# Optimization experiments

Measured on AMD Instinct MI355X. Metric: run time of the kernel, lower is better.

## Reference

```python
"""Hybrid bidirectional encoder block (1 layer) with parallel gated token-mixer branches.

Inputs:  x (BATCH, SEQ, D_MODEL) float32 plus per-layer parameters stacked on a leading DEPTH axis.
Output:  (BATCH, SEQ, D_MODEL) = final RMSNorm of the residual stream.

Per layer:
  h = RMSNorm(x)
  one combined input projection of h -> columns partitioned into
     mixer A (grid GQA): q (8 heads), k, v (2 kv heads), SiLU gate path (1024)
     mixer B (dilated sliding-window attention): q, k, v for 3 head groups of 4 heads,
              SiLU gate path (512)
     two per-channel merge-gate logits (D_MODEL each, one per branch)
  A: per-head RMS-normalised q/k, 2-D axial rotary (row/col of a GRID_W-wide grid),
     bidirectional dense attention swept in 128-query blocks.
  B: partial rotary (theta 5e5, first quarter of head dims); each head group g uses a
     (window, dilation) pair and attends to keys at offsets 0, +-d, +-2d, ... +-window/2
     (keys gathered by stride); group outputs per head slot are combined with weights
     proportional to their softmax denominators.
  each branch output * SiLU(gate path) -> branch projection to D_MODEL
  merged = sigmoid(gA) * branchA + sigmoid(gB) * branchB -> output projection -> residual add
"""
import jax, jax.numpy as jnp
from jax import lax
import numpy as np

D_MODEL = 2048
BATCH = 4
SEQ = 2048
DEPTH = 1

HEAD_DIM = 128
GRID_W = 64
NORM_EPS = 1e-6
Q_BLOCK = 128

A_Q_HEADS = 8
A_KV_HEADS = 2
A_WIDTH = A_Q_HEADS * HEAD_DIM
A_KV_WIDTH = A_KV_HEADS * HEAD_DIM
AXIAL_THETA = 10000.0

B_PATTERNS = ((128, 1), (512, 4), (2048, 16))
B_GROUPS = len(B_PATTERNS)
B_HEADS_PER_GROUP = 4
B_WIDTH = B_HEADS_PER_GROUP * HEAD_DIM
PARTIAL_ROPE_DIM = HEAD_DIM // 4
ROPE_THETA = 500000.0

IN_SIZES = (A_WIDTH, A_KV_WIDTH, A_KV_WIDTH, A_WIDTH,
            B_GROUPS * B_WIDTH, B_GROUPS * B_WIDTH, B_GROUPS * B_WIDTH, B_WIDTH,
            D_MODEL, D_MODEL)
IN_COLS = sum(IN_SIZES)


def rms_norm(x, g):
    xf = x.astype(jnp.float32)
    y = xf * lax.rsqrt(jnp.mean(xf * xf, axis=-1, keepdims=True) + NORM_EPS)
    return (y * g.astype(jnp.float32)).astype(x.dtype)


def rope_angles(pos, dim, theta):
    expo = jnp.arange(0, dim, 2, dtype=jnp.float32) / dim
    inv_freq = 1.0 / jnp.power(jnp.asarray(theta, jnp.float32), expo)
    ang = pos.astype(jnp.float32)[:, None] * inv_freq[None, :]
    return jnp.cos(ang), jnp.sin(ang)


def apply_rotary(x, cos, sin):
    x1, x2 = jnp.split(x, 2, axis=-1)
    c = cos[None, :, None, :].astype(x.dtype)
    s = sin[None, :, None, :].astype(x.dtype)
    return jnp.concatenate([x1 * c - x2 * s, x1 * s + x2 * c], axis=-1)


def axial_rotary(x, row_id, col_id):
    half = HEAD_DIM // 2
    cr, sr = rope_angles(row_id, half, AXIAL_THETA)
    cc, sc = rope_angles(col_id, half, AXIAL_THETA)
    return jnp.concatenate([apply_rotary(x[..., :half], cr, sr),
                            apply_rotary(x[..., half:], cc, sc)], axis=-1)


def partial_rotary(x, pos):
    c, s = rope_angles(pos, PARTIAL_ROPE_DIM, ROPE_THETA)
    return jnp.concatenate([apply_rotary(x[..., :PARTIAL_ROPE_DIM], c, s),
                            x[..., PARTIAL_ROPE_DIM:]], axis=-1)


def grid_gqa_attention(q, k, v):
    B, S, Hq, D = q.shape
    G = Hq // A_KV_HEADS
    nb = S // Q_BLOCK
    scale = D ** -0.5
    qb = q.reshape(B, nb, Q_BLOCK, A_KV_HEADS, G, D).transpose(1, 0, 2, 3, 4, 5)

    def block(q_blk):
        s = jnp.einsum('bqhgd,bkhd->bhgqk', q_blk, k).astype(jnp.float32) * scale
        p = jax.nn.softmax(s, axis=-1).astype(v.dtype)
        return jnp.einsum('bhgqk,bkhd->bqhgd', p, v)

    o = lax.map(block, qb)
    return o.transpose(1, 0, 2, 3, 4, 5).reshape(B, S, Hq * D)


def dilated_band_attention(q, k, v, dilation, half):
    """Keys at offsets k*dilation, |k| <= half, around each query (self included).
    q/k/v (B,S,H,D) -> output (B,S,H,D), log-denominator (B,S,H) float32."""
    B, S, H, D = q.shape
    L = S // dilation
    C = half
    nblk = -(-L // C)
    Lp = nblk * C
    scale = D ** -0.5

    def by_stride(t):
        return t.reshape(B, L, dilation, H, D).transpose(0, 2, 1, 3, 4)

    qr, kr, vr = by_stride(q), by_stride(k), by_stride(v)
    qr = jnp.pad(qr, ((0, 0), (0, 0), (0, Lp - L), (0, 0), (0, 0)))
    kv_pad = ((0, 0), (0, 0), (C, Lp - L + C), (0, 0), (0, 0))
    kp = jnp.pad(kr, kv_pad).reshape(B, dilation, nblk + 2, C, H, D)
    vp = jnp.pad(vr, kv_pad).reshape(B, dilation, nblk + 2, C, H, D)

    def band(t):
        return jnp.concatenate([t[:, :, :-2], t[:, :, 1:-1], t[:, :, 2:]], axis=3)

    kband, vband = band(kp), band(vp)
    qb = qr.reshape(B, dilation, nblk, C, H, D)

    qi = jnp.arange(C)[:, None]
    kj = jnp.arange(3 * C)[None, :]
    rel = kj - C - qi
    kpos = jnp.arange(nblk)[:, None, None] * C + kj[None] - C
    valid = (jnp.abs(rel) <= half)[None] & (kpos >= 0) & (kpos < L)

    s = jnp.einsum('brnqhe,brnkhe->brnhqk', qb, kband).astype(jnp.float32) * scale
    s = jnp.where(valid[None, None, :, None], s, -1e30)
    m = jnp.max(s, axis=-1, keepdims=True)
    p = jnp.exp(s - m)
    l = jnp.sum(p, axis=-1)
    o = jnp.einsum('brnhqk,brnkhe->brnqhe', p.astype(v.dtype), vband)
    o = o / l.transpose(0, 1, 2, 4, 3)[..., None].astype(o.dtype)
    lse = (m[..., 0] + jnp.log(l)).transpose(0, 1, 2, 4, 3)

    o = o.reshape(B, dilation, Lp, H, D)[:, :, :L].transpose(0, 2, 1, 3, 4).reshape(B, S, H, D)
    lse = lse.reshape(B, dilation, Lp, H)[:, :, :L].transpose(0, 2, 1, 3).reshape(B, S, H)
    return o, lse


def setup_inputs(seed: int = 0) -> dict:
    key = jax.random.key(seed)
    ks = jax.random.split(key, 10)
    f32 = jnp.float32
    x = jax.random.normal(ks[0], (BATCH, SEQ, D_MODEL), f32)
    norm_gain = 1.0 + 0.02 * jax.random.normal(ks[1], (DEPTH, D_MODEL), f32)
    w_in = jax.random.normal(ks[2], (DEPTH, D_MODEL, IN_COLS), f32) * D_MODEL ** -0.5
    q_norm_gain = 1.0 + 0.02 * jax.random.normal(ks[3], (DEPTH, HEAD_DIM), f32)
    k_norm_gain = 1.0 + 0.02 * jax.random.normal(ks[4], (DEPTH, HEAD_DIM), f32)
    merge_gate_bias = 0.01 * jax.random.normal(ks[5], (DEPTH, 2, D_MODEL), f32)
    w_branch_a = jax.random.normal(ks[6], (DEPTH, A_WIDTH, D_MODEL), f32) * A_WIDTH ** -0.5
    w_branch_b = jax.random.normal(ks[7], (DEPTH, B_WIDTH, D_MODEL), f32) * B_WIDTH ** -0.5
    w_out = jax.random.normal(ks[8], (DEPTH, D_MODEL, D_MODEL), f32) * D_MODEL ** -0.5
    final_norm_gain = 1.0 + 0.02 * jax.random.normal(ks[9], (D_MODEL,), f32)
    return {"x": x, "norm_gain": norm_gain, "w_in": w_in, "q_norm_gain": q_norm_gain,
            "k_norm_gain": k_norm_gain, "merge_gate_bias": merge_gate_bias,
            "w_branch_a": w_branch_a, "w_branch_b": w_branch_b, "w_out": w_out,
            "final_norm_gain": final_norm_gain}


def reference(x, norm_gain, w_in, q_norm_gain, k_norm_gain, merge_gate_bias,
              w_branch_a, w_branch_b, w_out, final_norm_gain):
    B, S, _ = x.shape
    rows = S // GRID_W
    row_grid, col_grid = jnp.meshgrid(jnp.arange(rows, dtype=jnp.int32),
                                      jnp.arange(GRID_W, dtype=jnp.int32), indexing='ij')
    row_id, col_id = row_grid.reshape(-1), col_grid.reshape(-1)
    pos = jnp.arange(S, dtype=jnp.int32)
    split_at = [int(c) for c in np.cumsum(IN_SIZES)[:-1]]

    for l in range(DEPTH):
        h = rms_norm(x, norm_gain[l])
        proj = jnp.einsum('bsd,dc->bsc', h, w_in[l])
        qa, ka, va, ga, qb, kb, vb, gb, za, zb = jnp.split(proj, split_at, axis=-1)

        qa = axial_rotary(rms_norm(qa.reshape(B, S, A_Q_HEADS, HEAD_DIM), q_norm_gain[l]), row_id, col_id)
        ka = axial_rotary(rms_norm(ka.reshape(B, S, A_KV_HEADS, HEAD_DIM), k_norm_gain[l]), row_id, col_id)
        va = va.reshape(B, S, A_KV_HEADS, HEAD_DIM)
        ya = grid_gqa_attention(qa, ka, va) * jax.nn.silu(ga)
        pa = jnp.einsum('bsc,cd->bsd', ya, w_branch_a[l])

        nh = B_GROUPS * B_HEADS_PER_GROUP
        qb = partial_rotary(qb.reshape(B, S, nh, HEAD_DIM), pos).reshape(B, S, B_GROUPS, B_HEADS_PER_GROUP, HEAD_DIM)
        kb = partial_rotary(kb.reshape(B, S, nh, HEAD_DIM), pos).reshape(B, S, B_GROUPS, B_HEADS_PER_GROUP, HEAD_DIM)
        vb = vb.reshape(B, S, B_GROUPS, B_HEADS_PER_GROUP, HEAD_DIM)
        outs, lses = [], []
        for g, (window, dilation) in enumerate(B_PATTERNS):
            o_g, lse_g = dilated_band_attention(qb[:, :, g], kb[:, :, g], vb[:, :, g],
                                                dilation, window // (2 * dilation))
            outs.append(o_g)
            lses.append(lse_g)
        wts = jax.nn.softmax(jnp.stack(lses, axis=0), axis=0)
        ob = jnp.sum(wts[..., None].astype(x.dtype) * jnp.stack(outs, axis=0), axis=0)
        yb = ob.reshape(B, S, B_WIDTH) * jax.nn.silu(gb)
        pb = jnp.einsum('bsc,cd->bsd', yb, w_branch_b[l])

        merged = (jax.nn.sigmoid(za + merge_gate_bias[l, 0]) * pa
                  + jax.nn.sigmoid(zb + merge_gate_bias[l, 1]) * pb)
        x = x + jnp.einsum('bsd,de->bse', merged, w_out[l])

    return rms_norm(x, final_norm_gain)
```

## Files before the change

kernel.hip:

```cpp
#include <hip/hip_runtime.h>
#include <cstdio>
#include <cstdint>
#include <cmath>
__device__ __forceinline__ int fresh_lane() { int l; asm volatile("v_mbcnt_lo_u32_b32 %0, -1, 0\n\tv_mbcnt_hi_u32_b32 %0, -1, %0" : "=v"(l)); return l; }
namespace pg8 {
#define PG8_LAS __attribute__((address_space(3)))
typedef unsigned short bf16_t;
typedef short bf16x8 __attribute__((ext_vector_type(8)));
typedef float f32x4 __attribute__((ext_vector_type(4)));
typedef unsigned u32x4 __attribute__((ext_vector_type(4)));
typedef int v4i_t __attribute__((ext_vector_type(4)));
constexpr int BM = 256, BK = 64, HALF = 128, HTB = HALF * BK * 2  , STAGE_BYTES = 8 * HTB, NXCD = 8;

__host__ __device__ __forceinline__ int lds_byte(int r, int c) { const int st = (r >> 4) * 2 + (c >> 5), rr = r & 15, cc = c & 31, ob = rr * 64 + cc * 2; return st * 1024 + (ob ^ (((ob >> 9) & 1) << 5)); }
__host__ __device__ __forceinline__ void stage_rc(int b, int& R, int& C) { const int st = b / 1024, sb = b % 1024, swz = sb ^ (((sb >> 9) & 1) << 5); R = (st >> 1) * 16 + swz / 64; C = (st & 1) * 32 + (swz % 64) / 2; }
__host__ __device__ __forceinline__ int perm32(int rho) { const int n = rho >> 4, i = rho & 15; return 8 * (i >> 2) + 4 * n + (i & 3); }

struct Unit { int pm, pn; };
struct Gemm { const bf16_t* A; const bf16_t* Bt; int M, N, K; };

struct StaticOrder {
    int nM, nN, nwg, G, c, WGM;
    __host__ __device__ void init(int M, int N, int G_, int c_, int wgm = 4) { nM = M / BM; nN = N / BM; nwg = nM * nN; G = G_; c = c_; WGM = wgm; }
    __host__ __device__ bool next(int i, Unit& u) const { const long L = (long)i * G + c; if (L >= nwg) return false; unit_of((int)L, u); return true; }
    __host__ __device__ bool unit_of(int L, Unit& u) const {
        int wgid = L; { const int q = nwg / NXCD, r = nwg % NXCD, xcd = wgid % NXCD, off = wgid / NXCD; wgid = (xcd < r ? xcd * (q + 1) : r * (q + 1) + (xcd - r) * q) + off; }
        const int nig = WGM * nN, gid = wgid / nig, fm = gid * WGM, gsz = (nM - fm) < WGM ? (nM - fm) : WGM;
        u.pm = fm + ((wgid % nig) % gsz); u.pn = (wgid % nig) / gsz; return true;
    }
    __device__ __forceinline__ void a_ready(const Unit&) const {}
    __device__ __forceinline__ void done(const Unit&) const {}
};


typedef float f32x2_cv __attribute__((ext_vector_type(2))); typedef __bf16 bf16x2_cv __attribute__((ext_vector_type(2)));
__device__ __forceinline__ unsigned cvt_pk_bf16(float lo, float hi) { const f32x2_cv v = {lo, hi}; return __builtin_bit_cast(unsigned, __builtin_convertvector(v, bf16x2_cv)); }
typedef float f32x2 __attribute__((ext_vector_type(2)));

template <bool F8> struct EpiIn {
    static constexpr bool PERM = false, AFTER_DRAIN = false, FP8 = F8, INIT_ACC = false; static constexpr int HOOK_T = -1;
    bf16_t* O; int ldc; const float* cosa; const float* sina; const float* cosp; const float* sinp; const float* qg; const float* kg; const float* bias; bf16_t* SA; bf16_t* SB; PG8_LAS float* red; float eps; float sc;
    __device__ __forceinline__ static unsigned long long pk4(const f32x4 v) { return (unsigned long long)cvt_pk_bf16(v[0], v[1]) | ((unsigned long long)cvt_pk_bf16(v[2], v[3]) << 32); }
    __device__ __forceinline__ void operator()(const f32x4 (&acc)[2][2][4][2], const Unit& u, int wr, int wc, int fr_, int fq_) const {
        (void)fr_; (void)fq_; const int ln_ = fresh_lane(), fr = ln_ & 15, fq = ln_ >> 4;
        const int pn = F8 ? (u.pn < 14 ? u.pn : u.pn + 16) : u.pn + 14; const int row0 = u.pm * BM + wr * 64 + fr;
        if (pn < 5) {
#pragma unroll
            for (int ai = 0; ai < 2; ++ai)
#pragma unroll
                for (int m = 0; m < 4; ++m)
#pragma unroll
                    for (int bj = 0; bj < 2; ++bj) { const f32x4 v0 = (acc[ai][bj][m][0] * sc), v1 = (acc[ai][bj][m][1] * sc);
                        float ss = (v0[0] * v0[0] + v0[1] * v0[1]) + (v0[2] * v0[2] + v0[3] * v0[3]) + (v1[0] * v1[0] + v1[1] * v1[1]) + (v1[2] * v1[2] + v1[3] * v1[3]);
                        ss += __shfl_xor(ss, 16); ss += __shfl_xor(ss, 32);
                        if (fq == 0) red[(ai * HALF + wr * 64 + m * 16 + fr) * 8 + bj * 4 + wc] = ss; }
            asm volatile("s_waitcnt lgkmcnt(0)" ::: "memory"); __builtin_amdgcn_s_barrier(); asm volatile("" ::: "memory");
            const int half = wc >> 1, i0 = 16 * (wc & 1) + 4 * fq;
            const float* g = (pn < 4) ? qg : kg;
            const f32x4 g0 = *(const f32x4*)(g + 64 * half + i0), g1 = *(const f32x4*)(g + 64 * half + 32 + i0);
#pragma unroll
            for (int ai = 0; ai < 2; ++ai)
#pragma unroll
                for (int m = 0; m < 4; ++m) { const int row = row0 + ai * HALF + m * 16, sq = row & 2047, pos = half ? (sq & 63) : (sq >> 6);
                    const f32x4 c = *(const f32x4*)(cosa + pos * 32 + i0), sn = *(const f32x4*)(sina + pos * 32 + i0);
#pragma unroll
                    for (int bj = 0; bj < 2; ++bj) { const f32x4 pr = *(const PG8_LAS f32x4*)(red + (ai * HALF + wr * 64 + m * 16 + fr) * 8 + bj * 4);
                        const float rs = rsqrtf(((pr[0] + pr[1]) + (pr[2] + pr[3])) * (1.f / 128.f) + eps);
                        const f32x4 y0 = (acc[ai][bj][m][0] * sc) * rs * g0, y1 = (acc[ai][bj][m][1] * sc) * rs * g1;
                        const f32x4 lo = y0 * c - y1 * sn, hi = y0 * sn + y1 * c;
                        bf16_t* p = O + (size_t)row * ldc + pn * BM + bj * HALF + 64 * half + i0;
                        *(unsigned long long*)p = pk4(lo); *(unsigned long long*)(p + 32) = pk4(hi); } }
        } else if (pn >= 10 && pn < 22 && wc == 0) {
            const int i0 = 4 * fq;
#pragma unroll
            for (int ai = 0; ai < 2; ++ai)
#pragma unroll
                for (int m = 0; m < 4; ++m) { const int row = row0 + ai * HALF + m * 16, sq = row & 2047;
                    const f32x4 c = *(const f32x4*)(cosp + sq * 16 + i0), sn = *(const f32x4*)(sinp + sq * 16 + i0);
#pragma unroll
                    for (int bj = 0; bj < 2; ++bj) { const f32x4 y0 = (acc[ai][bj][m][0] * sc), y1 = (acc[ai][bj][m][1] * sc);
                        const f32x4 lo = y0 * c - y1 * sn, hi = y0 * sn + y1 * c;
                        bf16_t* p = O + (size_t)row * ldc + pn * BM + bj * HALF + i0;
                        *(unsigned long long*)p = pk4(lo); *(unsigned long long*)(p + 16) = pk4(hi); } }
        } else if (pn >= 30) {
            const int which = pn >= 38 ? 1 : 0, pnz = pn - (which ? 38 : 30);
            const float* bs = bias + which * 2048 + pnz * BM + wc * 32 + 8 * fq;
            bf16_t* dst = (which ? SB : SA) + ((((size_t)(u.pm * 8 + pnz) * 8 + (wr * 4 + wc)) * 16) * 64 + (fq * 16 + fr)) * 8;
#pragma unroll
            for (int bj = 0; bj < 2; ++bj) { const f32x4 b0 = *(const f32x4*)(bs + bj * HALF), b1 = *(const f32x4*)(bs + bj * HALF + 4);
#pragma unroll
                for (int ai = 0; ai < 2; ++ai)
#pragma unroll
                    for (int m = 0; m < 4; ++m) { const f32x4 v0 = (acc[ai][bj][m][0] * sc) + b0, v1 = (acc[ai][bj][m][1] * sc) + b1; float sg[8];
#pragma unroll
                        for (int e = 0; e < 4; ++e) { sg[e] = __builtin_amdgcn_rcpf(1.f + __builtin_amdgcn_exp2f(v0[e] * -1.4426950408889634f)); sg[4 + e] = __builtin_amdgcn_rcpf(1.f + __builtin_amdgcn_exp2f(v1[e] * -1.4426950408889634f)); }
                        u32x4 w; w.x = cvt_pk_bf16(sg[0], sg[1]); w.y = cvt_pk_bf16(sg[2], sg[3]); w.z = cvt_pk_bf16(sg[4], sg[5]); w.w = cvt_pk_bf16(sg[6], sg[7]);
                        __builtin_nontemporal_store(w, (u32x4*)(dst + (ai * 8 + bj * 4 + m) * 512)); } }
        } else {
            const bool act = (pn >= 6 && pn < 10) || pn == 28 || pn == 29;
            const int col0 = pn * BM + wc * 32 + 8 * fq;
#pragma unroll
            for (int ai = 0; ai < 2; ++ai)
#pragma unroll
                for (int m = 0; m < 4; ++m) { bf16_t* rowp = O + (size_t)(row0 + ai * HALF + m * 16) * ldc + col0;
#pragma unroll
                    for (int bj = 0; bj < 2; ++bj) { f32x4 v0 = (acc[ai][bj][m][0] * sc), v1 = (acc[ai][bj][m][1] * sc);
                        if (act) {
#pragma unroll
                            for (int e = 0; e < 4; ++e) { v0[e] = v0[e] * __builtin_amdgcn_rcpf(1.f + __builtin_amdgcn_exp2f(v0[e] * -1.4426950408889634f)); v1[e] = v1[e] * __builtin_amdgcn_rcpf(1.f + __builtin_amdgcn_exp2f(v1[e] * -1.4426950408889634f)); } }
                        u32x4 w; w.x = cvt_pk_bf16(v0[0], v0[1]); w.y = cvt_pk_bf16(v0[2], v0[3]); w.z = cvt_pk_bf16(v1[0], v1[1]); w.w = cvt_pk_bf16(v1[2], v1[3]);
                        *(u32x4*)(rowp + bj * HALF) = w; } }
        }
    }
};
struct EpiMerge2 {
    static constexpr bool PERM = false, AFTER_DRAIN = false, FP8 = false; static constexpr int HOOK_T = 16; static constexpr bool INIT_ACC = false;
    const bf16_t* SA; const bf16_t* SB; bf16_t* O; int ldc;
    __device__ __forceinline__ void mid(f32x4 (&acc)[2][2][4][2], const Unit& u, int wr, int wc, int fr, int fq) const {
        int lane = fq * 16 + fr; asm volatile("" : "+v"(lane));
        const size_t base = ((((size_t)(u.pm * 8 + u.pn) * 8 + (wr * 4 + wc)) * 16) * 64 + lane) * 8;
#pragma unroll
        for (int f = 0; f < 16; ++f) { const int ai = f >> 3, bj = (f >> 2) & 1, m = f & 3;
            const u32x4 a = __builtin_nontemporal_load((const u32x4*)(SA + base + f * 512)), b = *(const u32x4*)(SB + base + f * 512);
            f32x4 r0, r1;
#pragma unroll
            for (int e = 0; e < 4; ++e) { const float q_lo = __uint_as_float(a[e] << 16) * __builtin_amdgcn_rcpf(__uint_as_float(b[e] << 16)), q_hi = __uint_as_float(a[e] & 0xffff0000u) * __builtin_amdgcn_rcpf(__uint_as_float(b[e] & 0xffff0000u));
                if (e < 2) { r0[2 * e] = q_lo; r0[2 * e + 1] = q_hi; } else { r1[2 * e - 4] = q_lo; r1[2 * e - 3] = q_hi; } }
            acc[ai][bj][m][0] *= r0; acc[ai][bj][m][1] *= r1; }
    }
    __device__ __forceinline__ void operator()(const f32x4 (&acc)[2][2][4][2], const Unit& u, int wr, int wc, int fr_, int fq_) const {
        (void)fr_; (void)fq_; const int ln_ = fresh_lane(), fr = ln_ & 15, fq = ln_ >> 4;
        const int lane = fq * 16 + fr, row0 = u.pm * BM + wr * 64 + fr, col0 = u.pn * BM + wc * 32 + 8 * fq;
        const size_t base = ((((size_t)(u.pm * 8 + u.pn) * 8 + (wr * 4 + wc)) * 16) * 64 + lane) * 8;
        bf16_t* Oq = O; asm volatile("" : "+s"(Oq));
        const __amdgpu_buffer_rsrc_t rsO = __builtin_amdgcn_make_buffer_rsrc((void*)Oq, 0, 8192 * 2048 * 2, 0x00020000);
#pragma unroll
        for (int f = 0; f < 16; ++f) { const int ai = f >> 3, bj = (f >> 2) & 1, m = f & 3;
            const u32x4 b = __builtin_nontemporal_load((const u32x4*)(SB + base + f * 512));
            const f32x4 v0 = acc[ai][bj][m][0], v1 = acc[ai][bj][m][1];
            u32x4 w; w.x = cvt_pk_bf16(v0[0] * __uint_as_float(b[0] << 16), v0[1] * __uint_as_float(b[0] & 0xffff0000u)); w.y = cvt_pk_bf16(v0[2] * __uint_as_float(b[1] << 16), v0[3] * __uint_as_float(b[1] & 0xffff0000u));
            w.z = cvt_pk_bf16(v1[0] * __uint_as_float(b[2] << 16), v1[1] * __uint_as_float(b[2] & 0xffff0000u)); w.w = cvt_pk_bf16(v1[2] * __uint_as_float(b[3] << 16), v1[3] * __uint_as_float(b[3] & 0xffff0000u));
            __builtin_amdgcn_raw_buffer_store_b128(w, rsO, (int)(((size_t)(row0 + ai * HALF + m * 16) * ldc + col0 + bj * HALF) * 2), 0, 16); }
    }
};
struct EpiResidNorm {
    static constexpr bool PERM = false, AFTER_DRAIN = true, FP8 = false, INIT_ACC = true; static constexpr int HOOK_T = -1;
    const float* base; float* out; int ldc; const float* gain; float* xb; unsigned* cnt; int ntn; float eps;
    __device__ __forceinline__ void init(f32x4 (&acc)[2][2][4][2], const Unit& u, int wr, int wc, int fr, int fq) const {
        const int row0 = u.pm * BM + wr * 64 + fr, col0 = u.pn * BM + wc * 32 + 4 * fq;
#pragma unroll
        for (int ai = 0; ai < 2; ++ai)
#pragma unroll
            for (int m = 0; m < 4; ++m) { const size_t off = (size_t)(row0 + ai * HALF + m * 16) * ldc + col0;
#pragma unroll
                for (int bj = 0; bj < 2; ++bj)
#pragma unroll
                    for (int n = 0; n < 2; ++n) acc[ai][bj][m][n] = __builtin_nontemporal_load((const f32x4*)(base + off + bj * HALF + n * 16)); }
    }
    __device__ __forceinline__ void fused(f32x4 (&acc)[2][2][4][2], const Unit& u, int wr, int wc, int fr_, int fq_, PG8_LAS unsigned char* lds, int wid, int lane) const {
        (void)fr_; (void)fq_; const int ln_ = fresh_lane(), fr = ln_ & 15, fq = ln_ >> 4;
        PG8_LAS float* Pp = (PG8_LAS float*)lds;
        PG8_LAS float* Sr = (PG8_LAS float*)(lds + 4096);
        const int row0 = u.pm * BM + wr * 64 + fr, col0 = u.pn * BM + wc * 32 + 4 * fq;
#pragma unroll
        for (int ai = 0; ai < 2; ++ai)
#pragma unroll
            for (int m = 0; m < 4; ++m) { float ss = 0.f;
#pragma unroll
                for (int bj = 0; bj < 2; ++bj)
#pragma unroll
                    for (int n = 0; n < 2; ++n) { const f32x4 o = acc[ai][bj][m][n];
                        ss += (o[0] * o[0] + o[1] * o[1]) + (o[2] * o[2] + o[3] * o[3]); }
                ss += __shfl_xor(ss, 16); ss += __shfl_xor(ss, 32);
                if (fq == 0) Pp[(ai * HALF + wr * 64 + m * 16 + fr) * 4 + wc] = ss; }
        asm volatile("s_waitcnt lgkmcnt(0)" ::: "memory"); __builtin_amdgcn_s_barrier(); asm volatile("" ::: "memory");
        const int tid = wid * 64 + lane;
        if (tid < 256) { const f32x4 p = *(const PG8_LAS f32x4*)(Pp + tid * 4);
            __hip_atomic_store(xb + (size_t)(u.pm * BM + tid) * 8 + u.pn, (p[0] + p[1]) + (p[2] + p[3]), __ATOMIC_RELAXED, __HIP_MEMORY_SCOPE_AGENT); }
        asm volatile("s_waitcnt vmcnt(0)" ::: "memory"); __builtin_amdgcn_s_barrier(); asm volatile("" ::: "memory");
        if (tid == 0) __hip_atomic_fetch_add(cnt + 64 * u.pm, 1u, __ATOMIC_RELAXED, __HIP_MEMORY_SCOPE_AGENT);
        if (wid == 0) { unsigned spins = 0;
            while ((unsigned)__builtin_amdgcn_readfirstlane(__hip_atomic_load(cnt + 64 * u.pm, __ATOMIC_RELAXED, __HIP_MEMORY_SCOPE_AGENT)) < (unsigned)ntn) { __builtin_amdgcn_s_sleep(2); if (++spins > (1u << 22)) break; }
            __builtin_amdgcn_fence(__ATOMIC_ACQUIRE, "agent"); }
        asm volatile("s_waitcnt vmcnt(0) lgkmcnt(0)" ::: "memory"); __builtin_amdgcn_s_barrier(); asm volatile("" ::: "memory");
        if (tid < 256) { const float* slot = xb + (size_t)(u.pm * BM + tid) * 8; float tot = 0.f;
#pragma unroll
            for (int t = 0; t < 8; ++t) tot += __hip_atomic_load(slot + t, __ATOMIC_RELAXED, __HIP_MEMORY_SCOPE_AGENT);
            Sr[tid] = rsqrtf(tot * (1.0f / 2048.0f) + eps); }
        asm volatile("s_waitcnt lgkmcnt(0)" ::: "memory"); __builtin_amdgcn_s_barrier(); asm volatile("" ::: "memory");
#pragma unroll
        for (int bj = 0; bj < 2; ++bj)
#pragma unroll
            for (int n = 0; n < 2; ++n) { const f32x4 g = *(const f32x4*)(gain + col0 + bj * HALF + n * 16);
#pragma unroll
                for (int ai = 0; ai < 2; ++ai)
#pragma unroll
                    for (int m = 0; m < 4; ++m) { const int rl = ai * HALF + wr * 64 + m * 16 + fr; const float rs = Sr[rl];
                        __builtin_nontemporal_store(acc[ai][bj][m][n] * rs * g, (f32x4*)(out + (size_t)(u.pm * BM + rl) * ldc + col0 + bj * HALF + n * 16)); } }
    }
};

template <class Epi, class Sched, bool ALIGN_EPI = false, bool SP2 = false>
__device__ __forceinline__ void gemm_phase(PG8_LAS unsigned char* lds, const Gemm g, const Sched& S, const Epi& E, const int wave_) {
    const int wid = wave_, lane = fresh_lane(), tid = wid * 64 + lane, wr = wid >> 2, wc = wid & 3, fr = lane & 15, fq = lane >> 4;
    const int K = g.K, nt = K / BK;
    unsigned voffA[2], voffB[2];
#pragma unroll
    for (int i = 0; i < 2; ++i) { int R, C; stage_rc(tid * 16 + i * 8192, R, C); const int Rb = Epi::PERM ? ((R & ~31) + perm32(R & 31)) : R;
        voffA[i] = (unsigned)(R * K + C) * 2u; voffB[i] = (unsigned)(Rb * K + C) * 2u; }
    const unsigned kstep = (unsigned)(BK * 2);
    const unsigned hstep = (unsigned)HALF * (unsigned)K * 2u;
    const unsigned tstep = 2u * hstep;
    const __amdgpu_buffer_rsrc_t rs_voffA = __builtin_amdgcn_make_buffer_rsrc((void*)g.A, 0, (int)((unsigned)g.M * (unsigned)K * 2u), 0x00020000);
    const __amdgpu_buffer_rsrc_t rs_voffB = __builtin_amdgcn_make_buffer_rsrc((void*)g.Bt, 0, (int)((unsigned)g.N * (unsigned)K * 2u), 0x00020000);
    const unsigned ldsw = (unsigned)wid * 1024u;
    const int aoff = lds_byte(wr * 64 + fr, fq * 8), boff = lds_byte(wc * 32 + fr, fq * 8);
#define PG8_SA(b, h) (((b) * 2 + (h)) * HTB)
#define PG8_SB(b, h) ((4 + (b) * 2 + (h)) * HTB)
#define PG8_STAGE(bufoff, goff, voff) do { _Pragma("unroll") for (int _i = 0; _i < 2; ++_i) \
        __builtin_amdgcn_raw_ptr_buffer_load_lds(rs_##voff, (PG8_LAS void*)(lds + (bufoff) + ldsw + _i * 8192), 16, (int)(voff)[_i], (int)(goff), 0, 0); } while (0)
#define PG8_LDA(dst, b, h) do { _Pragma("unroll") for (int m = 0; m < 4; ++m) _Pragma("unroll") for (int k = 0; k < 2; ++k) dst[m][k] = *(const PG8_LAS bf16x8*)(lds + PG8_SA(b, h) + aoff + m * 2048 + k * 1024); } while (0)
#define PG8_LDB(dst, b, h) do { _Pragma("unroll") for (int n = 0; n < 2; ++n) _Pragma("unroll") for (int k = 0; k < 2; ++k) dst[n][k] = *(const PG8_LAS bf16x8*)(lds + PG8_SB(b, h) + boff + n * 2048 + k * 1024); } while (0)
#define PG8_CAT(x, y) __builtin_shufflevector(__builtin_bit_cast(v4i_t, x), __builtin_bit_cast(v4i_t, y), 0, 1, 2, 3, 4, 5, 6, 7)
#define PG8_MMA(ai, bj, At, Bt) do { __builtin_amdgcn_s_setprio(1); _Pragma("unroll") for (int m = 0; m < 4; ++m) _Pragma("unroll") for (int n = 0; n < 2; ++n) { \
        if constexpr (Epi::FP8) acc[ai][bj][m][n] = __builtin_amdgcn_mfma_scale_f32_16x16x128_f8f6f4(PG8_CAT(Bt[n][0], Bt[n][1]), PG8_CAT(At[m][0], At[m][1]), acc[ai][bj][m][n], 0, 0, 0, 0x7f7f7f7f, 0, 0x7f7f7f7f); \
        else { _Pragma("unroll") for (int k = 0; k < 2; ++k) acc[ai][bj][m][n] = __builtin_amdgcn_mfma_f32_16x16x32_bf16(Bt[n][k], At[m][k], acc[ai][bj][m][n], 0, 0, 0); } } \
        __builtin_amdgcn_s_setprio(0); } while (0)
#define PG8_WAIT_V(n) asm volatile("s_waitcnt vmcnt(" #n ")" ::: "memory")
#define PG8_WAIT_L(n) asm volatile("s_waitcnt lgkmcnt(" #n ")" ::: "memory")
#define PG8_BAR __builtin_amdgcn_s_barrier()
#define PG8_SCHED __builtin_amdgcn_sched_barrier(0)
    Unit cur, nxt; int ui = 0;
    if (!S.next(0, cur)) return;
    f32x4 acc[2][2][4][2];
    if constexpr (Epi::INIT_ACC) E.init(acc, cur, wr, wc, fr, fq);
    else {
#pragma unroll
    for (int a = 0; a < 2; ++a)
#pragma unroll
        for (int b = 0; b < 2; ++b)
#pragma unroll
            for (int m = 0; m < 4; ++m)
#pragma unroll
                for (int n = 0; n < 2; ++n) acc[a][b][m][n] = (f32x4){0.f, 0.f, 0.f, 0.f};
    }
    bf16x8 At[4][2], B0[2][2], B1[2][2];
    unsigned cA = (unsigned)cur.pm * tstep, cB = (unsigned)cur.pn * tstep;
    S.a_ready(cur);
    if constexpr (SP2) {
        PG8_STAGE(PG8_SB(0, 0), cB, voffB); PG8_STAGE(PG8_SB(0, 1), cB + hstep, voffB); PG8_STAGE(PG8_SA(0, 0), cA, voffA); PG8_STAGE(PG8_SA(0, 1), cA + hstep, voffA);
        if (wr == 1) PG8_BAR;
        PG8_WAIT_V(2); PG8_BAR;
        PG8_STAGE(PG8_SB(1, 0), cB + kstep, voffB); PG8_STAGE(PG8_SA(1, 0), cA + kstep, voffA); PG8_STAGE(PG8_SB(1, 1), cB + hstep + kstep, voffB);
        PG8_WAIT_V(6); PG8_BAR;
    } else {
        PG8_STAGE(PG8_SB(0, 0), cB, voffB); PG8_STAGE(PG8_SA(0, 0), cA, voffA); PG8_STAGE(PG8_SB(0, 1), cB + hstep, voffB); PG8_STAGE(PG8_SA(0, 1), cA + hstep, voffA);
        if (wr == 1) PG8_BAR;
        PG8_WAIT_V(4); PG8_BAR;
        PG8_STAGE(PG8_SB(1, 0), cB + kstep, voffB); PG8_STAGE(PG8_SA(1, 0), cA + kstep, voffA); PG8_STAGE(PG8_SB(1, 1), cB + hstep + kstep, voffB);
        PG8_WAIT_V(6); PG8_BAR;
    }
    for (;;) {
        const bool has_next = S.next(ui + 1, nxt);
        const unsigned nA = has_next ? (unsigned)nxt.pm * tstep : cA, nB = has_next ? (unsigned)nxt.pn * tstep : cB;
        for (int t = 0; t < nt; t += 2) {
            if constexpr (Epi::HOOK_T >= 0) { if (t == Epi::HOOK_T) E.mid(acc, cur, wr, wc, fr, fq); }
            const bool last = (t == nt - 2);
            const unsigned a1 = cA + (unsigned)(t + 1) * kstep;
            const unsigned a2 = last ? nA : cA + (unsigned)(t + 2) * kstep, b2 = last ? nB : cB + (unsigned)(t + 2) * kstep;
            const unsigned a3 = a2 + kstep, b3 = b2 + kstep;
            if (last && has_next) S.a_ready(nxt);
            if constexpr (SP2) {
            PG8_LDB(B0, 0, 0); PG8_LDB(B1, 0, 1); PG8_SCHED; PG8_LDA(At, 0, 0); PG8_STAGE(PG8_SA(1, 1), a1 + hstep, voffA);
            PG8_WAIT_V(8); PG8_WAIT_L(0); PG8_BAR; PG8_MMA(0, 0, At, B0); PG8_MMA(0, 1, At, B1); PG8_BAR; PG8_SCHED;
            PG8_LDA(At, 0, 1); PG8_STAGE(PG8_SB(0, 0), b2, voffB); PG8_STAGE(PG8_SB(0, 1), b2 + hstep, voffB); PG8_STAGE(PG8_SA(0, 0), a2, voffA);
            PG8_WAIT_V(8); PG8_WAIT_L(0); PG8_BAR; PG8_MMA(1, 0, At, B0); PG8_MMA(1, 1, At, B1); PG8_BAR; PG8_SCHED;
            PG8_LDB(B0, 1, 0); PG8_LDB(B1, 1, 1); PG8_SCHED; PG8_LDA(At, 1, 0); PG8_STAGE(PG8_SA(0, 1), a2 + hstep, voffA);
            PG8_WAIT_V(8); PG8_WAIT_L(0); PG8_BAR; PG8_MMA(0, 0, At, B0); PG8_MMA(0, 1, At, B1); PG8_BAR; PG8_SCHED;
            PG8_LDA(At, 1, 1); PG8_STAGE(PG8_SB(1, 0), b3, voffB); PG8_STAGE(PG8_SB(1, 1), b3 + hstep, voffB); PG8_STAGE(PG8_SA(1, 0), a3, voffA);
// ... 192 lines not shown
  __syncthreads();
  { float* stg = (float*)(lds + wid * 16384);
#pragma unroll
    for (int r = 0; r < 16; ++r) { const int orow = crow(r, hi);
#pragma unroll
      for (int d0 = 0; d0 < 4; ++d0) stg[orow * 128 + d0 * 32 + r32] = o[d0][r] * rli[r]; }
    asm volatile("s_waitcnt lgkmcnt(0)" ::: "memory");
    const int ch = lane & 15, rb = lane >> 4;
    const bf16* Gw = Gb + (long)(wid * QBLK + rb) * LDQ + ch * 8; const int yoff = ((wid * QBLK + rb) * LDY + ch * 8) * 2;
    bf16* Yq = Yb; asm volatile("" : "+s"(Yq));
    const __amdgpu_buffer_rsrc_t rsY = __builtin_amdgcn_make_buffer_rsrc((void*)Yq, 0, 0x40000000, 0x00020000);
    u32x4 gq[8];
#pragma unroll
    for (int i = 0; i < 8; ++i) gq[i] = *(const u32x4*)(Gw + (long)(4 * i) * LDQ);
#pragma unroll
    for (int i = 0; i < 8; ++i) { const float* sp = stg + (4 * i + rb) * 128 + ch * 8;
      const f32x4_ a = *(const f32x4_*)sp, b = *(const f32x4_*)(sp + 4); u32x4 w;
      w[0] = cvtpk(a[0] * __uint_as_float(gq[i][0] << 16), a[1] * __uint_as_float(gq[i][0] & 0xffff0000u));
      w[1] = cvtpk(a[2] * __uint_as_float(gq[i][1] << 16), a[3] * __uint_as_float(gq[i][1] & 0xffff0000u));
      w[2] = cvtpk(b[0] * __uint_as_float(gq[i][2] << 16), b[1] * __uint_as_float(gq[i][2] & 0xffff0000u));
      w[3] = cvtpk(b[2] * __uint_as_float(gq[i][3] << 16), b[3] * __uint_as_float(gq[i][3] & 0xffff0000u));
      __builtin_amdgcn_raw_buffer_store_b128(w, rsY, yoff + (4 * i) * LDY * 2, 0, 16); } }
  __syncthreads();
#undef SLOAD
#undef SWRITE
#undef SWAIT
#undef RESC
}

__device__ __forceinline__ void attn_band_unit(const bf16* __restrict__ P, bf16* __restrict__ OG, float* __restrict__ LSE, int g, int b, int h, int blk, int cqb, int ckb, int cvb, int seqlen, int ntok, char* lds, const int wave_) {
  using St = Stage<bf16>;
  const int wid = wave_, lane = fresh_lane(), tid = wid * 64 + lane, r32 = lane & 31, hi = lane >> 5;
  bf16* V_lds = (bf16*)lds; bf16* K_lds = (bf16*)(lds + 2 * SHM_V);
  float* ws = (float*)(lds + 2 * SHM_V + 2 * SHM_K) + wid * 64; float* li_l = ws; float* al_l = ws + 32;
  const int dil = (g == 0) ? 1 : (g == 1 ? 4 : 16), head = g * 4 + h;
  int rq, lq0, ntile, t_lo, res0;
  if (g < 2) { const int kb = (g == 0) ? blk : (blk & 1), nt_all = seqlen / dil / 64; res0 = (g == 0) ? 0 : (blk >> 1);
    rq = res0; lq0 = 256 * kb + 32 * wid; t_lo = (4 * kb - 1 < 0) ? 0 : 4 * kb - 1; const int t_hi = (4 * kb + 5 > nt_all) ? nt_all : 4 * kb + 5; ntile = t_hi - t_lo; }
  else { res0 = 2 * blk; rq = res0 + (wid >> 2); lq0 = 32 * (wid & 3); t_lo = 0; ntile = 4; }
  const long tok0 = (long)b * seqlen;
  const bf16* Pq = P + cqb + head * D; const bf16* Pk = P + ckb + head * D; const bf16* Pv = P + cvb + head * D;
  float m_reg = -1e30f, l_reg = 0; f32x16 o[4] = {}; bf16x8 qr[8];
  { const bf16* Qw = Pq + (tok0 + (long)(lq0 + r32) * dil + rq) * LDQ + hi * 8;
#pragma unroll
    for (int d0 = 0; d0 < 8; ++d0) qr[d0] = St::ld8(Qw + d0 * 16); }
  const int sr = tid >> 4, sc = (tid & 15) * 8, vst0 = v_st(sr, sc), vst1 = v_st(32 + sr, sc);
  const int vb0 = (int)(uintptr_t)V_lds + v_rd_base(lane);
  typename St::T vs0, vs1, ks0, ks1, vt0, vt1, kt0, kt1;
#define TILE_RK(tt) ((g < 2) ? res0 : res0 + ((tt) >> 1))
#define TILE_LK0(tt) ((g < 2) ? 64 * (t_lo + (tt)) : 64 * ((tt) & 1))
#define BLOAD(tt, V0, V1, K0, K1) do { const int rk_ = TILE_RK(tt), lk_ = TILE_LK0(tt); const long ta = (tok0 + (long)(lk_ + sr) * dil + rk_) * LDK + sc, tb = (tok0 + (long)(lk_ + 32 + sr) * dil + rk_) * LDK + sc; \
    V0 = St::ld8(Pv + ta); V1 = St::ld8(Pv + tb); K0 = St::ld8(Pk + ta); K1 = St::ld8(Pk + tb); } while (0)
#define BWRITE(V0, V1, K0, K1) do { *(bf16x8*)((char*)V_lds + vst0) = V0; *(bf16x8*)((char*)V_lds + vst1) = V1; const int kc = sc * 2; \
    *(bf16x8*)((char*)K_lds + KSWZ(sr, kc)) = K0; *(bf16x8*)((char*)K_lds + KSWZ(32 + sr, kc)) = K1; } while (0)
#define BCOMPUTE(tt) do { const int rk = TILE_RK(tt), lk0 = TILE_LK0(tt); \
    const bool need = (rk == rq) && (lk0 + 63 >= lq0 - 64) && (lk0 <= lq0 + 95); \
    if (need) { \
      f32x16 p0, p1; float mn, alpha; bf16x8 pa0, pa1, pa2, pa3; \
      qkt(p0, p1, K_lds, qr, r32, hi); \
      const int dd = lk0 - lq0 - r32 + 4 * hi;                      \
      _Pragma("unroll") for (int r = 0; r < 16; ++r) { const int d0_ = dd + (r & 3) + 8 * (r >> 2), d1_ = d0_ + 32; \
        if (d0_ < -64 || d0_ > 64) p0[r] = -INFINITY; if (d1_ < -64 || d1_ > 64) p1[r] = -INFINITY; } \
      partialSM(p0, p1, m_reg, mn, alpha); \
      if (__any(alpha < 1.f)) { if (hi == 0) al_l[r32] = alpha; asm volatile("s_waitcnt lgkmcnt(0)" ::: "memory"); \
        _Pragma("unroll") for (int d = 0; d < 4; ++d) _Pragma("unroll") for (int r = 0; r < 16; ++r) o[d][r] *= al_l[crow(r, hi)]; } \
      finishSM(p0, p1, alpha, l_reg, pa0, pa1, pa2, pa3); SBAR(); \
      pv_d0(o, vb0, pa0, pa1, pa2, pa3); \
    } } while (0)
  BLOAD(0, vs0, vs1, ks0, ks1); if (ntile > 1) BLOAD(1, vt0, vt1, kt0, kt1);
  for (int tt = 0; tt < ntile; tt += 2) {
    __syncthreads();
    BWRITE(vs0, vs1, ks0, ks1);
    __syncthreads();
    if (tt + 2 < ntile) BLOAD(tt + 2, vs0, vs1, ks0, ks1);
    BCOMPUTE(tt);
    if (tt + 1 < ntile) {
      __syncthreads();
      BWRITE(vt0, vt1, kt0, kt1);
      __syncthreads();
      if (tt + 3 < ntile) BLOAD(tt + 3, vt0, vt1, kt0, kt1);
      BCOMPUTE(tt + 1);
    }
  }
#undef BWRITE
#undef BCOMPUTE
#undef BLOAD
#undef TILE_RK
#undef TILE_LK0
  if (hi == 0) li_l[r32] = l_reg; asm volatile("s_waitcnt lgkmcnt(0)" ::: "memory");
  float rli[16];
#pragma unroll
  for (int r = 0; r < 16; ++r) rli[r] = __builtin_amdgcn_rcpf(li_l[crow(r, hi)]);
  __syncthreads();
  { float* stg = (float*)(lds + wid * 16384);
#pragma unroll
    for (int r = 0; r < 16; ++r) { const int orow = crow(r, hi);
#pragma unroll
      for (int d0 = 0; d0 < 4; ++d0) stg[orow * 128 + d0 * 32 + r32] = o[d0][r] * rli[r]; }
    asm volatile("s_waitcnt lgkmcnt(0)" ::: "memory");
    const int ch = lane & 15, rb = lane >> 4;
    bf16* OGq = OG; asm volatile("" : "+s"(OGq));
    const __amdgpu_buffer_rsrc_t rsOG = __builtin_amdgcn_make_buffer_rsrc((void*)OGq, 0, 3 * 8192 * 512 * 2, 0x00020000);
#pragma unroll
    for (int i = 0; i < 8; ++i) { const int row = 4 * i + rb; const float* sp = stg + row * 128 + ch * 8;
      const f32x4_ a = *(const f32x4_*)sp, b = *(const f32x4_*)(sp + 4); u32x4 w;
      w[0] = cvtpk(a[0], a[1]); w[1] = cvtpk(a[2], a[3]); w[2] = cvtpk(b[0], b[1]); w[3] = cvtpk(b[2], b[3]);
      __builtin_amdgcn_raw_buffer_store_b128(w, rsOG, (int)(((long)g * ntok * 512 + h * D + ch * 8 + (tok0 + (long)(lq0 + row) * dil + rq) * 512) * 2), 0, 16); } }
  if (hi == 0) __hip_atomic_store(LSE + ((long)g * ntok + tok0 + (long)(lq0 + r32) * dil + rq) * 4 + h, m_reg * SCALE + __logf(l_reg), __ATOMIC_RELAXED, __HIP_MEMORY_SCOPE_AGENT);
  __syncthreads();
}
}

typedef unsigned short bf16_t;
constexpr int BATCH = 4, SEQ = 2048, DM = 2048, NTOK = BATCH * SEQ, NC = 11776;
constexpr int C_QA = 0, C_KA = 1024, C_VA = 1280, C_GA = 1536, C_QB = 2560, C_KB = 4096, C_VB = 5632, C_GB = 7168, C_ZA = 7680, C_ZB = 9728;
constexpr float EPS = 1e-6f;
constexpr float H8_SCALE = 4.0f, W8_SCALE = 64.0f;
constexpr size_t MiB = 1u << 20;
constexpr int PITCH = 7680;
constexpr size_t WS_CTL = 0, WS_TAB = 1 * MiB, WS_XB = 1 * MiB + 512 * 1024, WS_WTIN = 2 * MiB, WS_WTAB = 48 * MiB, WS_WTO = 54 * MiB, WS_HB = 64 * MiB, WS_P = 96 * MiB, WS_Y = 216 * MiB, WS_OG = 240 * MiB, WS_LSE = 264 * MiB,
                 WS_SA = 266 * MiB, WS_SB = 298 * MiB, WS_H8 = 330 * MiB, WS_WTZ8 = 346 * MiB, WS_END = 361 * MiB;

#define LAS __attribute__((address_space(3)))
typedef float f32x4 __attribute__((ext_vector_type(4)));
typedef unsigned v4u __attribute__((ext_vector_type(4)));
constexpr int NWAVES = 8;
constexpr int LDS_BYTES = 147456;

__device__ __forceinline__ float bf2f(bf16_t h) { return __uint_as_float(((unsigned)h) << 16); }
__device__ __forceinline__ unsigned f2bf_u(float f) { unsigned u = __float_as_uint(f); return (u + 0x7fffu + ((u >> 16) & 1u)) >> 16; }
__device__ __forceinline__ bf16_t f2bf(float f) { return (bf16_t)f2bf_u(f); }
__device__ __forceinline__ unsigned pk2(float lo, float hi) { return f2bf_u(lo) | (f2bf_u(hi) << 16); }
__device__ __forceinline__ float wave_sum(float v) {
#pragma unroll
    for (int o = 1; o < 64; o <<= 1) v += __shfl_xor(v, o);
    return v;
}

__device__ __forceinline__ int colmap(int kind, int p) {
    const int bj = p >> 7, wc = (p >> 5) & 3, n = (p >> 4) & 1, fq = (p >> 2) & 3, j = p & 3;
    const int gen = 128 * bj + 32 * wc + 8 * fq + 4 * n + j;
    if (kind == 0) return p;
    if (kind == 1) return gen;
    if (kind == 2) return 128 * bj + 64 * (wc >> 1) + 32 * n + 16 * (wc & 1) + 4 * fq + j;
    return wc == 0 ? p : gen;
}
__device__ __forceinline__ int kind_in(int pn) { return pn < 5 ? 2 : ((pn >= 10 && pn < 22) ? 3 : 1); }

struct TrSrc { const float* W; int N; bf16_t* WT; int ldt, koff, kindsel; unsigned char* wt8; int n8; };
__device__ __forceinline__ void tr_load(const TrSrc& t, int item, int lane, f32x4 (&v)[8]) {
    const int nblk = t.N / 32, kb = item / nblk, nb = item % nblk, k0 = 64 * kb, n0 = 32 * nb;
    const int np = n0 + 4 * (lane & 7), pn = np >> 8;
    const int kind = t.kindsel < 0 ? kind_in(pn) : t.kindsel;
    const float* src = t.W + (size_t)(k0 + (lane >> 3)) * t.N + (pn << 8) + colmap(kind, np & 255);
#pragma unroll
    for (int i = 0; i < 8; ++i) v[i] = __builtin_nontemporal_load((const f32x4*)(src + (size_t)(8 * i) * t.N));
}
__device__ __forceinline__ void tr_store(const TrSrc& t, int item, int lane, const f32x4 (&v)[8], LAS float* scr) {
    const int nblk = t.N / 32, kb = item / nblk, nb = item % nblk, k0 = 64 * kb, n0 = 32 * nb;
    { LAS float* d = scr + (lane >> 3) * 33 + 4 * (lane & 7);
#pragma unroll
      for (int i = 0; i < 8; ++i) { d[i * 264 + 0] = v[i][0]; d[i * 264 + 1] = v[i][1]; d[i * 264 + 2] = v[i][2]; d[i * 264 + 3] = v[i][3]; } }
    asm volatile("s_waitcnt lgkmcnt(0)" ::: "memory");
    const int c = lane & 7;
    const int pn_ = n0 >> 8; const bool is8 = t.wt8 != nullptr && (n0 >= t.n8 || pn_ < 14);
    const int n8row = n0 >= t.n8 ? n0 - t.n8 + 14 * 256 : n0;
    if (is8) {
#pragma unroll
        for (int j = 0; j < 4; ++j) { const int n = (lane >> 3) + 8 * j; const LAS float* sp = scr + (8 * c) * 33 + n;
            int lo = 0, hi = 0;
            lo = __builtin_amdgcn_cvt_pk_fp8_f32(sp[0 * 33] * W8_SCALE, sp[1 * 33] * W8_SCALE, lo, false); lo = __builtin_amdgcn_cvt_pk_fp8_f32(sp[2 * 33] * W8_SCALE, sp[3 * 33] * W8_SCALE, lo, true);
            hi = __builtin_amdgcn_cvt_pk_fp8_f32(sp[4 * 33] * W8_SCALE, sp[5 * 33] * W8_SCALE, hi, false); hi = __builtin_amdgcn_cvt_pk_fp8_f32(sp[6 * 33] * W8_SCALE, sp[7 * 33] * W8_SCALE, hi, true);
            *(unsigned long long*)(t.wt8 + (size_t)(n8row + n) * t.ldt + k0 + 8 * c) = (unsigned long long)(unsigned)lo | ((unsigned long long)(unsigned)hi << 32); }
    } else {
#pragma unroll
    for (int j = 0; j < 4; ++j) { const int n = (lane >> 3) + 8 * j; const LAS float* sp = scr + (8 * c) * 33 + n;
        v4u o; o.x = pk2(sp[0 * 33], sp[1 * 33]); o.y = pk2(sp[2 * 33], sp[3 * 33]); o.z = pk2(sp[4 * 33], sp[5 * 33]); o.w = pk2(sp[6 * 33], sp[7 * 33]);
        *(v4u*)(t.WT + (size_t)(n0 + n) * t.ldt + t.koff + k0 + 8 * c) = o; }
    }
    asm volatile("s_waitcnt lgkmcnt(0)" ::: "memory");
}
__device__ __forceinline__ void tr_matrix(const TrSrc& t, int nitems, int gw, int NGW, int lane, LAS float* scr) {
    f32x4 a[8], b[8];
    int it = gw;
    if (it < nitems) tr_load(t, it, lane, a);
    for (; it < nitems; it += 2 * NGW) {
        const bool hb = it + NGW < nitems;
        if (hb) tr_load(t, it + NGW, lane, b);
        tr_store(t, it, lane, a, scr);
        if (hb) { if (it + 2 * NGW < nitems) tr_load(t, it + 2 * NGW, lane, a); tr_store(t, it + NGW, lane, b, scr); }
    }
}
__device__ __forceinline__ void rms_row_load(const float* xrow, int lane, f32x4 (&v)[8]) {
    const f32x4* xr = (const f32x4*)xrow + lane;
#pragma unroll
    for (int j = 0; j < 8; ++j) v[j] = __builtin_nontemporal_load(xr + 64 * j);
}
__device__ __forceinline__ void rms_row_store(const f32x4 (&v)[8], const float* gain, bf16_t* orow, unsigned char* orow8, int lane) {
    const f32x4* gr = (const f32x4*)gain + lane; float s = 0.f;
#pragma unroll
    for (int j = 0; j < 8; ++j) s += (v[j].x * v[j].x + v[j].y * v[j].y) + (v[j].z * v[j].z + v[j].w * v[j].w);
    const float rs = rsqrtf(wave_sum(s) * (1.f / DM) + EPS);
    unsigned long long* o8 = (unsigned long long*)orow + lane;
    unsigned* q8 = (unsigned*)orow8 + lane;
#pragma unroll
    for (int j = 0; j < 8; ++j) { const f32x4 g = gr[64 * j]; const f32x4 y = v[j] * rs * g;
        o8[64 * j] = (unsigned long long)pk2(y.x, y.y) | ((unsigned long long)pk2(y.z, y.w) << 32);
        int w = 0; w = __builtin_amdgcn_cvt_pk_fp8_f32(y.x * H8_SCALE, y.y * H8_SCALE, w, false); w = __builtin_amdgcn_cvt_pk_fp8_f32(y.z * H8_SCALE, y.w * H8_SCALE, w, true);
        q8[64 * j] = (unsigned)w; }
}
__device__ __forceinline__ void rms_rows(const float* x, const float* gain, bf16_t* H, unsigned char* H8, int m0, int step, int nrows, int lane) {
    f32x4 a[8], b[8];
    int m = m0;
    if (m < nrows) rms_row_load(x + (size_t)m * DM, lane, a);
    for (; m < nrows; m += 2 * step) {
        const bool hb = m + step < nrows;
        if (hb) rms_row_load(x + (size_t)(m + step) * DM, lane, b);
        rms_row_store(a, gain, H + (size_t)m * DM, H8 + (size_t)m * DM, lane);
        if (hb) { if (m + 2 * step < nrows) rms_row_load(x + (size_t)(m + 2 * step) * DM, lane, a); rms_row_store(b, gain, H + (size_t)(m + step) * DM, H8 + (size_t)(m + step) * DM, lane); }
    }
}

#define XB_TMO      128
#define XB_XCNT(j)  (256  + 64 * (j))
#define XB_XSUB(j)  (1280 + 64 * (j))
#define XB_XGEN(j)  (2304 + 64 * (j))
#define XB_TOP      3328
#define XB_TOPGEN   3392
#define XCD_BAR_WORDS 3456
#define XB_SPIN_CAP (1u << 18)

__device__ __forceinline__ unsigned xb_ld(unsigned* p)              { return __hip_atomic_load(p, __ATOMIC_RELAXED, __HIP_MEMORY_SCOPE_AGENT); }
__device__ __forceinline__ unsigned xb_add(unsigned* p, unsigned v) { return __hip_atomic_fetch_add(p, v, __ATOMIC_RELAXED, __HIP_MEMORY_SCOPE_AGENT); }
__device__ __forceinline__ unsigned xb_xcc_id() { return (unsigned)__builtin_amdgcn_s_getreg((3 << 11) | 20) & 0xFu; }
#define XB_SPIN(cond, bar) do { unsigned _sp = 0; while (cond) { __builtin_amdgcn_s_sleep(1); \
    if ((++_sp & 255u) == 0u) { if (xb_ld(&(bar)[XB_TMO])) break; if (_sp > XB_SPIN_CAP) { atomicAdd(&(bar)[XB_TMO], 1u); break; } } } } while (0)

struct XcdBarrier {
    unsigned* bar; unsigned x;
    volatile LAS unsigned* st;
};

__device__ __forceinline__ XcdBarrier xcd_barrier_post(unsigned* bar, volatile LAS unsigned* st) {
    XcdBarrier b; b.bar = bar; b.x = xb_xcc_id(); b.st = st;
    if (threadIdx.x == 0) (void)xb_add(&bar[XB_XCNT(b.x)], 1u);
    return b;
}
__device__ __forceinline__ void xcd_barrier_complete(unsigned* bar, unsigned x, unsigned& nloc, unsigned& nx) {
    const unsigned G = gridDim.x * gridDim.y * gridDim.z;
    unsigned sum, cnt, mine, sp = 0u;
    for (;;) {
        sum = 0u; cnt = 0u; mine = 0u;
#pragma unroll
        for (unsigned j = 0; j < 16; ++j) { const unsigned c = xb_ld(&bar[XB_XCNT(j)]); sum += c; cnt += (c > 0u) ? 1u : 0u; mine = (j == x) ? c : mine; }
        if (sum == G) break;
        __builtin_amdgcn_s_sleep(1);
        if ((++sp & 255u) == 0u) { if (xb_ld(&bar[XB_TMO])) break; if (sp > XB_SPIN_CAP) { atomicAdd(&bar[XB_TMO], 1u); break; } }
    }
    nloc = mine > 0u ? mine : 1u; nx = cnt > 0u ? cnt : 1u;
}

__device__ __forceinline__ void xcd_barrier(const XcdBarrier& b, const int wave_) {
    asm volatile("s_waitcnt vmcnt(0)" ::: "memory");
    __syncthreads();
    if (wave_ == 0 && fresh_lane() == 0) {
        unsigned* bar = b.bar;
        __builtin_amdgcn_s_waitcnt(0);
        unsigned nloc = b.st[0], nx = b.st[1];
        if (nloc == 0u) { xcd_barrier_complete(bar, b.x, nloc, nx); b.st[0] = nloc; b.st[1] = nx; }
        const unsigned old = xb_add(&bar[XB_XSUB(b.x)], 1u);
        const unsigned gen = old / nloc;
        if (old + 1u == (gen + 1u) * nloc) {
            __builtin_amdgcn_fence(__ATOMIC_RELEASE, "agent");
            asm volatile("s_waitcnt vmcnt(0)" ::: "memory");
            const unsigned og = xb_add(&bar[XB_TOP], 1u);
            const unsigned tg = og / nx;
            if (og + 1u == (tg + 1u) * nx) xb_add(&bar[XB_TOPGEN], 1u);
            else XB_SPIN(xb_ld(&bar[XB_TOPGEN]) == tg, bar);
            __builtin_amdgcn_fence(__ATOMIC_ACQUIRE, "agent");
            xb_add(&bar[XB_XGEN(b.x)], 1u);
            asm volatile("s_waitcnt vmcnt(0)" ::: "memory");
        } else {
            XB_SPIN(xb_ld(&bar[XB_XGEN(b.x)]) == gen, bar);
            __builtin_amdgcn_fence(__ATOMIC_ACQUIRE, "agent");
            asm volatile("s_waitcnt vmcnt(0)" ::: "memory");
        }
    }
    __syncthreads();
}

struct Args { const float* in[10]; float* out; unsigned char* ws; int ph_lo, ph_hi; };

__global__ void __launch_bounds__(NWAVES * 64, 2) mk_fwd(Args args) {
    extern __shared__ __attribute__((aligned(16))) unsigned char lds[];
    const int wave = __builtin_amdgcn_readfirstlane((int)threadIdx.x >> 6);
#define TID_LANE const int lane = fresh_lane(); const int tid = wave * 64 + lane; (void)tid; (void)lane;
    const int G = gridDim.x, bx = blockIdx.x;
    const int vcu = (G % 8 == 0) ? (bx % 8) * (G / 8) + bx / 8 : bx;
    unsigned char* ws = args.ws;
    const float* x = args.in[0]; const float* ng = args.in[1]; const float* w_in = args.in[2];
    bf16_t* WT_IN = (bf16_t*)(ws + WS_WTIN); bf16_t* HB = (bf16_t*)(ws + WS_HB); bf16_t* P = (bf16_t*)(ws + WS_P);
    float* COSA = (float*)(ws + WS_TAB); float* SINA = COSA + 2048; float* COSP = COSA + 4096; float* SINP = COSP + 32768;
    bf16_t* OG = (bf16_t*)(ws + WS_OG); float* LSE = (float*)(ws + WS_LSE); unsigned* CTL = (unsigned*)(ws + WS_CTL) + 4096;
    bf16_t* WT_AB = (bf16_t*)(ws + WS_WTAB); bf16_t* WT_O = (bf16_t*)(ws + WS_WTO); bf16_t* Y = (bf16_t*)(ws + WS_Y); bf16_t* MG = HB; unsigned char* H8 = ws + WS_H8; unsigned char* WTZ8 = ws + WS_WTZ8; bf16_t* SA = (bf16_t*)(ws + WS_SA); bf16_t* SB = (bf16_t*)(ws + WS_SB); float* XB = (float*)(ws + WS_XB); unsigned* PCNT = (unsigned*)(ws + WS_CTL) + 8192; unsigned* PC2 = (unsigned*)(ws + WS_CTL) + 10240;
    const int lo = args.ph_lo, hi = args.ph_hi;
    volatile LAS unsigned* MISC = (volatile LAS unsigned*)((LAS unsigned char*)lds + 131072 + 320);
    if (threadIdx.x < 32) MISC[threadIdx.x] = 0u;
// ... 139 lines not shown
```

Measured before the change: 514.0 us.

## Interleave merge-gate column tiles so epilogue precomputes gate ratio and reciprocal

New measurement: 508.8 us. About the same (-1.0%).

```diff
diff --git a/kernel.hip b/kernel.hip
--- a/kernel.hip
+++ b/kernel.hip
@@ -83,19 +83,23 @@
                         bf16_t* p = O + (size_t)row * ldc + pn * BM + bj * HALF + i0;
                         *(unsigned long long*)p = pk4(lo); *(unsigned long long*)(p + 16) = pk4(hi); } }
         } else if (pn >= 30) {
-            const int which = pn >= 38 ? 1 : 0, pnz = pn - (which ? 38 : 30);
-            const float* bs = bias + which * 2048 + pnz * BM + wc * 32 + 8 * fq;
-            bf16_t* dst = (which ? SB : SA) + ((((size_t)(u.pm * 8 + pnz) * 8 + (wr * 4 + wc)) * 16) * 64 + (fq * 16 + fr)) * 8;
-#pragma unroll
-            for (int bj = 0; bj < 2; ++bj) { const f32x4 b0 = *(const f32x4*)(bs + bj * HALF), b1 = *(const f32x4*)(bs + bj * HALF + 4);
-#pragma unroll
-                for (int ai = 0; ai < 2; ++ai)
-#pragma unroll
-                    for (int m = 0; m < 4; ++m) { const f32x4 v0 = (acc[ai][bj][m][0] * sc) + b0, v1 = (acc[ai][bj][m][1] * sc) + b1; float sg[8];
-#pragma unroll
-                        for (int e = 0; e < 4; ++e) { sg[e] = __builtin_amdgcn_rcpf(1.f + __builtin_amdgcn_exp2f(v0[e] * -1.4426950408889634f)); sg[4 + e] = __builtin_amdgcn_rcpf(1.f + __builtin_amdgcn_exp2f(v1[e] * -1.4426950408889634f)); }
-                        u32x4 w; w.x = cvt_pk_bf16(sg[0], sg[1]); w.y = cvt_pk_bf16(sg[2], sg[3]); w.z = cvt_pk_bf16(sg[4], sg[5]); w.w = cvt_pk_bf16(sg[6], sg[7]);
-                        __builtin_nontemporal_store(w, (u32x4*)(dst + (ai * 8 + bj * 4 + m) * 512)); } }
+            const int gq = pn - 30;
+            const float* bs = bias + gq * HALF + wc * 32 + 8 * fq;
+            const f32x4 a0 = *(const f32x4*)bs, a1 = *(const f32x4*)(bs + 4), b0 = *(const f32x4*)(bs + 2048), b1 = *(const f32x4*)(bs + 2048 + 4);
+            const size_t fo = ((((size_t)(u.pm * 8 + (gq >> 1)) * 8 + (wr * 4 + wc)) * 16 + (gq & 1) * 4) * 64 + (fq * 16 + fr)) * 8;
+#pragma unroll
+            for (int ai = 0; ai < 2; ++ai)
+#pragma unroll
+                for (int m = 0; m < 4; ++m) { const f32x4 za0 = (acc[ai][0][m][0] * sc) + a0, za1 = (acc[ai][0][m][1] * sc) + a1, zb0 = (acc[ai][1][m][0] * sc) + b0, zb1 = (acc[ai][1][m][1] * sc) + b1;
+                    float rr[8], ss[8];
+#pragma unroll
+                    for (int e = 0; e < 4; ++e) { const float ea0 = 1.f + __builtin_amdgcn_exp2f(za0[e] * -1.4426950408889634f), ea1 = 1.f + __builtin_amdgcn_exp2f(za1[e] * -1.4426950408889634f);
+                        const float eb0 = 1.f + __builtin_amdgcn_exp2f(zb0[e] * -1.4426950408889634f), eb1 = 1.f + __builtin_amdgcn_exp2f(zb1[e] * -1.4426950408889634f);
+                        rr[e] = eb0 * __builtin_amdgcn_rcpf(ea0); rr[4 + e] = eb1 * __builtin_amdgcn_rcpf(ea1); ss[e] = __builtin_amdgcn_rcpf(eb0); ss[4 + e] = __builtin_amdgcn_rcpf(eb1); }
+                    u32x4 w; w.x = cvt_pk_bf16(rr[0], rr[1]); w.y = cvt_pk_bf16(rr[2], rr[3]); w.z = cvt_pk_bf16(rr[4], rr[5]); w.w = cvt_pk_bf16(rr[6], rr[7]);
+                    __builtin_nontemporal_store(w, (u32x4*)(SA + fo + (ai * 8 + m) * 512));
+                    w.x = cvt_pk_bf16(ss[0], ss[1]); w.y = cvt_pk_bf16(ss[2], ss[3]); w.z = cvt_pk_bf16(ss[4], ss[5]); w.w = cvt_pk_bf16(ss[6], ss[7]);
+                    __builtin_nontemporal_store(w, (u32x4*)(SB + fo + (ai * 8 + m) * 512)); }
         } else {
             const bool act = (pn >= 6 && pn < 10) || pn == 28 || pn == 29;
             const int col0 = pn * BM + wc * 32 + 8 * fq;
@@ -121,10 +125,10 @@
         const size_t base = ((((size_t)(u.pm * 8 + u.pn) * 8 + (wr * 4 + wc)) * 16) * 64 + lane) * 8;
 #pragma unroll
         for (int f = 0; f < 16; ++f) { const int ai = f >> 3, bj = (f >> 2) & 1, m = f & 3;
-            const u32x4 a = __builtin_nontemporal_load((const u32x4*)(SA + base + f * 512)), b = *(const u32x4*)(SB + base + f * 512);
+            const u32x4 a = __builtin_nontemporal_load((const u32x4*)(SA + base + f * 512));
             f32x4 r0, r1;
 #pragma unroll
-            for (int e = 0; e < 4; ++e) { const float q_lo = __uint_as_float(a[e] << 16) * __builtin_amdgcn_rcpf(__uint_as_float(b[e] << 16)), q_hi = __uint_as_float(a[e] & 0xffff0000u) * __builtin_amdgcn_rcpf(__uint_as_float(b[e] & 0xffff0000u));
+            for (int e = 0; e < 4; ++e) { const float q_lo = __uint_as_float(a[e] << 16), q_hi = __uint_as_float(a[e] & 0xffff0000u);
                 if (e < 2) { r0[2 * e] = q_lo; r0[2 * e + 1] = q_hi; } else { r1[2 * e - 4] = q_lo; r1[2 * e - 3] = q_hi; } }
             acc[ai][bj][m][0] *= r0; acc[ai][bj][m][1] *= r1; }
     }
@@ -623,7 +627,9 @@
     const int nblk = t.N / 32, kb = item / nblk, nb = item % nblk, k0 = 64 * kb, n0 = 32 * nb;
     const int np = n0 + 4 * (lane & 7), pn = np >> 8;
     const int kind = t.kindsel < 0 ? kind_in(pn) : t.kindsel;
-    const float* src = t.W + (size_t)(k0 + (lane >> 3)) * t.N + (pn << 8) + colmap(kind, np & 255);
+    const int pq = np & 255;
+    const int scol = (t.wt8 != nullptr && pn >= 30) ? (pq < 128 ? 7680 : 9728) + 128 * (pn - 30) + colmap(1, pq & 127) : (pn << 8) + colmap(kind, pq);
+    const float* src = t.W + (size_t)(k0 + (lane >> 3)) * t.N + scol;
 #pragma unroll
     for (int i = 0; i < 8; ++i) v[i] = __builtin_nontemporal_load((const f32x4*)(src + (size_t)(8 * i) * t.N));
 }
```
